# Performance work log

Measured on AMD Instinct MI355X. Metric: run time of the kernel, lower is better.

## Reference

```python
import jax, jax.numpy as jnp
from jax import lax
import numpy as np

D_MODEL = 1024
BATCH = 2
SEQ = 8192
DEPTH = 2

N_MIXERS = 2
N_HEADS = 16
HEAD_DIM = D_MODEL // N_HEADS
N_KV_GROUPS = 2
HEADS_PER_GROUP = N_HEADS // N_KV_GROUPS
KV_DIM = N_KV_GROUPS * HEAD_DIM
N_BRANCH = 3
CMP_STRIDE = 16
CMP_BLOCK = 2 * CMP_STRIDE
CMP_HIDDEN = 256
SEL_BLOCK = 64
SEL_TOPK = 16
WINDOW = 512
Q_BLOCK = 128
ROPE_THETA = 10000.0
IN_SIZES = (D_MODEL,) + (KV_DIM,) * 6 + (N_BRANCH * N_HEADS,)
IN_COLS = sum(IN_SIZES)
POOL_WINDOWS = (2, 4, 8, 16)
N_POOL_GROUPS = len(POOL_WINDOWS)
POOL_GROUP_DIM = D_MODEL // N_POOL_GROUPS
D_FF = 2816
CONV_WIDTH = 3
NORM_EPS = 1e-6
NEG_INF = -1e30
FORCE_BONUS = 1e4


def rmsnorm(x, g):
    xf = x.astype(jnp.float32)
    y = xf * lax.rsqrt(jnp.mean(xf * xf, axis=-1, keepdims=True) + NORM_EPS)
    return (y * g.astype(jnp.float32)).astype(x.dtype)


def rope_tables(pos):
    inv = 1.0 / (ROPE_THETA ** (jnp.arange(0, HEAD_DIM, 2, dtype=jnp.float32) / HEAD_DIM))
    ang = pos.astype(jnp.float32)[:, None] * inv[None, :]
    return jnp.cos(ang), jnp.sin(ang)


def apply_rope(a, cos, sin):
    a1, a2 = jnp.split(a.astype(jnp.float32), 2, axis=-1)
    c, s = cos[:, None, :], sin[:, None, :]
    return jnp.concatenate([a1 * c - a2 * s, a1 * s + a2 * c], axis=-1).astype(a.dtype)


def masked_softmax(s, mask):
    s = jnp.where(mask, s.astype(jnp.float32), NEG_INF)
    return jax.nn.softmax(s, axis=-1) * jnp.any(mask, axis=-1, keepdims=True)


def compress_blocks(a, pos_emb, w1, b1, w2, b2):
    B, T, G, dh = a.shape
    c = a.reshape(B, T // CMP_STRIDE, CMP_STRIDE, G, dh)
    blocks = jnp.concatenate([c[:, :-1], c[:, 1:]], axis=2) + pos_emb[:, None, :]
    flat = blocks.transpose(0, 1, 3, 2, 4).reshape(B, T // CMP_STRIDE - 1, G, CMP_BLOCK * dh)
    return jax.nn.gelu(flat @ w1 + b1) @ w2 + b2


def cmp_sel_overlap(n_cmp, n_blk):
    j = np.arange(n_cmp)[:, None]
    s = np.arange(n_blk)[None, :]
    lo = np.maximum(j * CMP_STRIDE, s * SEL_BLOCK)
    hi = np.minimum(j * CMP_STRIDE + CMP_BLOCK, (s + 1) * SEL_BLOCK)
    return jnp.asarray(np.clip(hi - lo, 0, None) / CMP_BLOCK, dtype=jnp.float32)


def gather_blocks(blocks, sel):
    return jax.vmap(jax.vmap(lambda bl, idx: bl[idx]))(blocks, sel)


def nsa_mixer(h, w_in, ck_pos, ck_w1, ck_b1, ck_w2, ck_b2,
              cv_pos, cv_w1, cv_b1, cv_w2, cv_b2, w_out):
    B, T, _ = h.shape
    G, HG, dh = N_KV_GROUPS, HEADS_PER_GROUP, HEAD_DIM
    n_cmp = T // CMP_STRIDE - 1
    n_blk = T // SEL_BLOCK
    n_sel = min(SEL_TOPK, n_blk)
    n_chunks = T // Q_BLOCK
    scale = HEAD_DIM ** -0.5
    split_at = [int(v) for v in np.cumsum(IN_SIZES)[:-1]]
    q, k_c, v_c, k_s, v_s, k_w, v_w, g_logit = jnp.split(h @ w_in, split_at, axis=-1)
    q = q.reshape(B, T, N_HEADS, dh)
    k_c, v_c, k_s, v_s, k_w, v_w = [a.reshape(B, T, G, dh) for a in (k_c, v_c, k_s, v_s, k_w, v_w)]
    cos, sin = rope_tables(jnp.arange(T))
    q = apply_rope(q, cos, sin)
    k_s = apply_rope(k_s, cos, sin)
    k_w = apply_rope(k_w, cos, sin)
    kc = compress_blocks(k_c, ck_pos, ck_w1, ck_b1, ck_w2, ck_b2)
    vc = compress_blocks(v_c, cv_pos, cv_w1, cv_b1, cv_w2, cv_b2)
    cmp_end = jnp.arange(n_cmp) * CMP_STRIDE + (CMP_BLOCK - 1)
    ccos, csin = rope_tables(cmp_end)
    kc = apply_rope(kc, ccos, csin)
    qg = q.reshape(B, T, G, HG, dh).transpose(0, 2, 3, 1, 4)
    kc = kc.transpose(0, 2, 1, 3)
    vc = vc.transpose(0, 2, 1, 3)
    kb = k_s.transpose(0, 2, 1, 3).reshape(B, G, n_blk, SEL_BLOCK, dh)
    vb = v_s.transpose(0, 2, 1, 3).reshape(B, G, n_blk, SEL_BLOCK, dh)
    pad_w = ((0, 0), (0, 0), (WINDOW, 0), (0, 0))
    kw = jnp.pad(k_w.transpose(0, 2, 1, 3), pad_w)
    vw = jnp.pad(v_w.transpose(0, 2, 1, 3), pad_w)
    gates = jax.nn.sigmoid(g_logit).reshape(B, T, G, HG, N_BRANCH).transpose(0, 2, 3, 1, 4)
    overlap = cmp_sel_overlap(n_cmp, n_blk)
    blk_ids = jnp.arange(n_blk)
    win_off = jnp.arange(Q_BLOCK + WINDOW)
    sel_off = jnp.arange(SEL_BLOCK)

    def chunk(i):
        s0 = i * Q_BLOCK
        t = s0 + jnp.arange(Q_BLOCK)
        qb = lax.dynamic_slice_in_dim(qg, s0, Q_BLOCK, axis=3)
        m_c = cmp_end[None, :] <= t[:, None]
        p_c = masked_softmax(jnp.einsum('bghqd,bgnd->bghqn', qb, kc) * scale, m_c)
        o_c = jnp.einsum('bghqn,bgnd->bghqd', p_c.astype(vc.dtype), vc)
        imp = jnp.einsum('bghqn,ns->bgqs', p_c, overlap)
        cur = t // SEL_BLOCK
        forced = (blk_ids == 0) | (blk_ids == cur[:, None]) | (blk_ids == cur[:, None] - 1)
        score = jnp.where(blk_ids <= cur[:, None], imp + FORCE_BONUS * forced, NEG_INF)
        _, sel = lax.top_k(score, n_sel)
        kg = gather_blocks(kb, sel)
        vg = gather_blocks(vb, sel)
        tok = sel[..., None] * SEL_BLOCK + sel_off
        m_s = (tok <= t[:, None, None]).reshape(B, G, 1, Q_BLOCK, n_sel * SEL_BLOCK)
        s_s = jnp.einsum('bghqd,bgqnkd->bghqnk', qb, kg).reshape(B, G, HG, Q_BLOCK, n_sel * SEL_BLOCK)
        p_s = masked_softmax(s_s * scale, m_s).reshape(B, G, HG, Q_BLOCK, n_sel, SEL_BLOCK)
        o_s = jnp.einsum('bghqnk,bgqnkd->bghqd', p_s.astype(vg.dtype), vg)
        kwb = lax.dynamic_slice_in_dim(kw, s0, Q_BLOCK + WINDOW, axis=2)
        vwb = lax.dynamic_slice_in_dim(vw, s0, Q_BLOCK + WINDOW, axis=2)
        kpos = s0 - WINDOW + win_off
        m_w = (kpos[None, :] <= t[:, None]) & (kpos[None, :] > t[:, None] - WINDOW) & (kpos[None, :] >= 0)
        p_w = masked_softmax(jnp.einsum('bghqd,bgkd->bghqk', qb, kwb) * scale, m_w)
        o_w = jnp.einsum('bghqk,bgkd->bghqd', p_w.astype(vwb.dtype), vwb)
        gb = lax.dynamic_slice_in_dim(gates, s0, Q_BLOCK, axis=3)
        return gb[..., 0:1] * o_c + gb[..., 1:2] * o_s + gb[..., 2:3] * o_w

    o = lax.map(chunk, jnp.arange(n_chunks))
    o = o.transpose(1, 0, 4, 2, 3, 5).reshape(B, T, D_MODEL)
    return o @ w_out


def pool_mixer(h, pool_w, pool_b, pool_scale):
    B, T, _ = h.shape
    hf = h.astype(jnp.float32)
    csum = jnp.pad(jnp.cumsum(hf, axis=1), ((0, 0), (1, 0), (0, 0)))
    count_base = jnp.arange(1, T + 1, dtype=jnp.float32)[:, None]
    outs = []
    for g, w in enumerate(POOL_WINDOWS):
        sl = slice(g * POOL_GROUP_DIM, (g + 1) * POOL_GROUP_DIM)
        c = csum[..., sl]
        lag = jnp.pad(c, ((0, 0), (w - 1, 0), (0, 0)))[:, :T]
        count = jnp.minimum(count_base, float(w))
        outs.append((c[:, 1:] - lag) / count - hf[..., sl])
    pooled = jnp.stack(outs, axis=2)
    y = jnp.einsum('btgc,gcd->btgd', pooled, pool_w.astype(jnp.float32)) + pool_b
    return (y.reshape(B, T, D_MODEL) * pool_scale).astype(h.dtype)


def conv_ffn(h, w_up, conv_w, conv_b, w_down):
    u = h @ w_up
    T = u.shape[1]
    up = jnp.pad(u, ((0, 0), (CONV_WIDTH - 1, 0), (0, 0)))
    conv = sum(conv_w[k] * up[:, k:k + T] for k in range(CONV_WIDTH)) + conv_b
    gate, val = jnp.split(conv, 2, axis=-1)
    return (jax.nn.silu(gate) * val) @ w_down


def setup_inputs(seed: int = 0) -> dict:
    key = jax.random.key(seed)
    ks = iter(jax.random.split(key, 40))
    f32 = jnp.float32

    def w(shape, fan_in):
        return jax.random.normal(next(ks), shape, f32) * (fan_in ** -0.5)

    def gain(n):
        return 1.0 + 0.02 * jax.random.normal(next(ks), (n,), f32)

    def bias(shape):
        return 0.01 * jax.random.normal(next(ks), shape, f32)

    def ffn_params():
        return (gain(D_MODEL), w((D_MODEL, 2 * D_FF), D_MODEL),
                w((CONV_WIDTH, 2 * D_FF), CONV_WIDTH), bias((2 * D_FF,)),
                w((D_FF, D_MODEL), D_FF))

    x = jax.random.normal(next(ks), (BATCH, SEQ, D_MODEL), f32)
    norm_mix_0 = gain(D_MODEL)
    nsa_w_in = w((D_MODEL, IN_COLS), D_MODEL)
    cmp_k_pos = 0.02 * jax.random.normal(next(ks), (CMP_BLOCK, HEAD_DIM), f32)
    cmp_k_w1 = w((CMP_BLOCK * HEAD_DIM, CMP_HIDDEN), CMP_BLOCK * HEAD_DIM)
    cmp_k_b1 = bias((CMP_HIDDEN,))
    cmp_k_w2 = w((CMP_HIDDEN, HEAD_DIM), CMP_HIDDEN)
    cmp_k_b2 = bias((HEAD_DIM,))
    cmp_v_pos = 0.02 * jax.random.normal(next(ks), (CMP_BLOCK, HEAD_DIM), f32)
    cmp_v_w1 = w((CMP_BLOCK * HEAD_DIM, CMP_HIDDEN), CMP_BLOCK * HEAD_DIM)
    cmp_v_b1 = bias((CMP_HIDDEN,))
    cmp_v_w2 = w((CMP_HIDDEN, HEAD_DIM), CMP_HIDDEN)
    cmp_v_b2 = bias((HEAD_DIM,))
    nsa_w_out = w((D_MODEL, D_MODEL), D_MODEL)
    norm_ffn_0, ffn_up_0, ffn_conv_w_0, ffn_conv_b_0, ffn_down_0 = ffn_params()
    norm_mix_1 = gain(D_MODEL)
    pool_w = w((N_POOL_GROUPS, POOL_GROUP_DIM, POOL_GROUP_DIM), POOL_GROUP_DIM)
    pool_b = bias((N_POOL_GROUPS, POOL_GROUP_DIM))
    pool_scale = 1.0 + 0.1 * jax.random.normal(next(ks), (D_MODEL,), f32)
    norm_ffn_1, ffn_up_1, ffn_conv_w_1, ffn_conv_b_1, ffn_down_1 = ffn_params()
    norm_final = gain(D_MODEL)
    return {
        'x': x, 'norm_mix_0': norm_mix_0, 'nsa_w_in': nsa_w_in,
        'cmp_k_pos': cmp_k_pos, 'cmp_k_w1': cmp_k_w1, 'cmp_k_b1': cmp_k_b1,
        'cmp_k_w2': cmp_k_w2, 'cmp_k_b2': cmp_k_b2,
        'cmp_v_pos': cmp_v_pos, 'cmp_v_w1': cmp_v_w1, 'cmp_v_b1': cmp_v_b1,
        'cmp_v_w2': cmp_v_w2, 'cmp_v_b2': cmp_v_b2, 'nsa_w_out': nsa_w_out,
        'norm_ffn_0': norm_ffn_0, 'ffn_up_0': ffn_up_0, 'ffn_conv_w_0': ffn_conv_w_0,
        'ffn_conv_b_0': ffn_conv_b_0, 'ffn_down_0': ffn_down_0,
        'norm_mix_1': norm_mix_1, 'pool_w': pool_w, 'pool_b': pool_b, 'pool_scale': pool_scale,
        'norm_ffn_1': norm_ffn_1, 'ffn_up_1': ffn_up_1, 'ffn_conv_w_1': ffn_conv_w_1,
        'ffn_conv_b_1': ffn_conv_b_1, 'ffn_down_1': ffn_down_1, 'norm_final': norm_final,
    }


def reference(x, norm_mix_0, nsa_w_in, cmp_k_pos, cmp_k_w1, cmp_k_b1, cmp_k_w2, cmp_k_b2,
              cmp_v_pos, cmp_v_w1, cmp_v_b1, cmp_v_w2, cmp_v_b2, nsa_w_out,
              norm_ffn_0, ffn_up_0, ffn_conv_w_0, ffn_conv_b_0, ffn_down_0,
              norm_mix_1, pool_w, pool_b, pool_scale,
              norm_ffn_1, ffn_up_1, ffn_conv_w_1, ffn_conv_b_1, ffn_down_1, norm_final):
    mixers = [
        lambda h: nsa_mixer(h, nsa_w_in, cmp_k_pos, cmp_k_w1, cmp_k_b1, cmp_k_w2, cmp_k_b2,
# ... rest of the reference not shown
```

## Files before the change

kernel.hip:

```cpp
#include <hip/hip_runtime.h>
#include <hip/hip_cooperative_groups.h>
#include <cstdio>
#include <cstdint>
namespace cg = cooperative_groups;

#define LAS __attribute__((address_space(3)))
typedef unsigned short bf16_t;
typedef short bf16x8 __attribute__((ext_vector_type(8)));
typedef short s16x4 __attribute__((ext_vector_type(4)));
typedef float f32x4 __attribute__((ext_vector_type(4)));
typedef unsigned u32x4 __attribute__((ext_vector_type(4)));
typedef unsigned u32x2 __attribute__((ext_vector_type(2)));

constexpr int T = 8192, D = 1024, M = 16384, FF = 2816, UP = 5632, NIN = 2048;
constexpr float EPS = 1e-6f;
constexpr float QSCALE = 0.125f * 1.4426950408889634f;
constexpr size_t MiB = 1u << 20;
constexpr size_t WS_ROPE = 1 * MiB;
constexpr size_t WS_SSP = 3 * MiB;
constexpr size_t WS_C1P = 4 * MiB;
constexpr size_t WS_RSTD = 4 * MiB + 256 * 1024;
constexpr size_t WS_HB = 5 * MiB;
constexpr size_t WS_FB = 8 * MiB;
constexpr size_t WS_GATE = 11 * MiB;
constexpr size_t WS_WIN = 16 * MiB, WS_WOUT = 20 * MiB, WS_WUP0 = 22 * MiB, WS_WUP1 = 33 * MiB, WS_WDN0 = 44 * MiB, WS_WDN1 = 50 * MiB;
constexpr size_t WS_WPOOL = 56 * MiB, WS_WC1K = 57 * MiB, WS_WC1V = 58 * MiB, WS_WC2K = 59 * MiB, WS_WC2V = 59 * MiB + 512 * 1024;
constexpr size_t WS_XB = 64 * MiB;
constexpr size_t WS_Q = 96 * MiB;
constexpr size_t WS_KC = 128 * MiB, WS_VC = 132 * MiB, WS_KS = 136 * MiB, WS_VST = 140 * MiB, WS_KW = 144 * MiB, WS_VWT = 148 * MiB;
constexpr size_t WS_KCC = 152 * MiB, WS_VCT = 153 * MiB, WS_HIDK = 154 * MiB, WS_HIDV = 155 * MiB;
constexpr size_t WS_O = 160 * MiB;
constexpr size_t WS_ACT = 96 * MiB;
constexpr size_t WS_POOLED = 192 * MiB;
constexpr int LDS_RING = 131072, LDS_BYTES = 155648;

__device__ __forceinline__ unsigned cvt_pk_bf16(float lo, float hi) { unsigned r; asm volatile("v_cvt_pk_bf16_f32 %0, %1, %2" : "=v"(r) : "v"(lo), "v"(hi)); return r; }
__device__ __forceinline__ float bf2f(unsigned short b) { return __uint_as_float((unsigned)b << 16); }
__device__ __forceinline__ float ex2(float x) { return __builtin_amdgcn_exp2f(x); }
__device__ __forceinline__ float rcp(float x) { return __builtin_amdgcn_rcpf(x); }
__device__ __forceinline__ float sigmoidf_(float x) { return rcp(1.0f + ex2(-1.4426950408889634f * x)); }
__device__ __forceinline__ void unpk8(const u32x4 v, f32x4& lo, f32x4& hi) { lo = (f32x4){__uint_as_float(v.x << 16), __uint_as_float(v.x & 0xffff0000u), __uint_as_float(v.y << 16), __uint_as_float(v.y & 0xffff0000u)}; hi = (f32x4){__uint_as_float(v.z << 16), __uint_as_float(v.z & 0xffff0000u), __uint_as_float(v.w << 16), __uint_as_float(v.w & 0xffff0000u)}; }
__device__ __forceinline__ int perm8(int a) { return (a & ~31) | (16 * ((a >> 2) & 1) + 4 * ((a >> 3) & 3) + (a & 3)); }
__device__ __forceinline__ int vperm(int kk) { return (kk & 32) | (((kk >> 2) & 3) << 3) | (((kk >> 4) & 1) << 2) | (kk & 3); }
__device__ __forceinline__ int swap45(int a) { return (a & ~48) | (((a >> 4) & 1) << 5) | (((a >> 5) & 1) << 4); }
template <int CTRL> __device__ __forceinline__ float dppf(float x) { return __builtin_bit_cast(float, __builtin_amdgcn_mov_dpp(__builtin_bit_cast(int, x), CTRL, 0xf, 0xf, true)); }
__device__ __forceinline__ float xrow16_max(float x) {
    auto s = __builtin_amdgcn_permlane16_swap(__float_as_uint(x), __float_as_uint(x), false, false); x = fmaxf(__uint_as_float(s[0]), __uint_as_float(s[1]));
    auto t = __builtin_amdgcn_permlane32_swap(__float_as_uint(x), __float_as_uint(x), false, false); return fmaxf(__uint_as_float(t[0]), __uint_as_float(t[1])); }
__device__ __forceinline__ float xrow16_sum(float x) {
    auto s = __builtin_amdgcn_permlane16_swap(__float_as_uint(x), __float_as_uint(x), false, false); x = __uint_as_float(s[0]) + __uint_as_float(s[1]);
    auto t = __builtin_amdgcn_permlane32_swap(__float_as_uint(x), __float_as_uint(x), false, false); return __uint_as_float(t[0]) + __uint_as_float(t[1]); }
__device__ __forceinline__ float sum8(float x) { x += dppf<0xB1>(x); x += dppf<0x4E>(x); x += dppf<0x141>(x); return x; }
#define LDS_WAIT() asm volatile("s_waitcnt lgkmcnt(0)" ::: "memory")
#define WG_BAR() do { asm volatile("s_waitcnt lgkmcnt(0)" ::: "memory"); __builtin_amdgcn_s_barrier(); asm volatile("" ::: "memory"); } while (0)

namespace pg8 {
constexpr int BM = 256, BK = 64, HALF = 128, HTB = HALF * BK * 2, NXCD = 8, WGM = 8;
__host__ __device__ __forceinline__ int lds_byte(int r, int c) { const int st = (r >> 4) * 2 + (c >> 5), rr = r & 15, cc = c & 31, ob = rr * 64 + cc * 2; return st * 1024 + (ob ^ (((ob >> 9) & 1) << 5)); }
__host__ __device__ __forceinline__ void stage_rc(int b, int& R, int& C) { const int st = b / 1024, sb = b % 1024, swz = sb ^ (((sb >> 9) & 1) << 5); R = (st >> 1) * 16 + swz / 64; C = (st & 1) * 32 + (swz % 64) / 2; }
struct Unit { int pm, pn; };
struct Gemm { const bf16_t* A; const bf16_t* Bt; int M, N, K, lda, apn; };
struct StaticOrder {
    int nM, nN, nwg, G, c;
    __device__ void init(int M_, int N_, int G_, int c_) { nM = M_ / BM; nN = N_ / BM; nwg = nM * nN; G = G_; c = c_; }
    __device__ bool next(int i, Unit& u) const {
        const long L = (long)i * G + c; if (L >= nwg) return false;
        int wgid = (int)L; { const int q = nwg / NXCD, r = nwg % NXCD, xcd = wgid % NXCD, off = wgid / NXCD; wgid = (xcd < r ? xcd * (q + 1) : r * (q + 1) + (xcd - r) * q) + off; }
        const int nig = WGM * nN, gid = wgid / nig, fm = gid * WGM, gsz = (nM - fm) < WGM ? (nM - fm) : WGM;
        u.pm = fm + ((wgid % nig) % gsz); u.pn = (wgid % nig) / gsz; return true;
    }
};
template <class Epi>
__device__ __forceinline__ void gemm_phase(LAS unsigned char* lds, LAS unsigned char* ldsx, const Gemm g, const StaticOrder& S, const Epi& E) {
    int tid = threadIdx.x; asm volatile("" : "+v"(tid));
    const int wid = __builtin_amdgcn_readfirstlane(tid >> 6), lane = tid & 63, wr = wid >> 2, wc = wid & 3, fr = lane & 15, fq = lane >> 4;
    const int K = g.K, nt = K / BK;
    unsigned voffA[2], voffB[2];
#pragma unroll
    for (int i = 0; i < 2; ++i) { int R, C; stage_rc(tid * 16 + i * 8192, R, C); voffA[i] = (unsigned)(R * g.lda + C) * 2u; voffB[i] = (unsigned)(R * K + C) * 2u; }
    const size_t kstep = (size_t)(BK * 2);
    const size_t hstepA = (size_t)HALF * g.lda * 2, tstepA = 2 * hstepA, hstepB = (size_t)HALF * K * 2, tstepB = 2 * hstepB;
    const unsigned ldsw = (unsigned)wid * 1024u;
    const int aoff = lds_byte(wr * 64 + fr, fq * 8), boff = lds_byte(wc * 32 + fr, fq * 8);
#define PG8_SA(b, h) (((b) * 2 + (h)) * HTB)
#define PG8_SB(b, h) ((4 + (b) * 2 + (h)) * HTB)
#define PG8_STAGE(bufoff, gbase, voff) do { _Pragma("unroll") for (int _i = 0; _i < 2; ++_i) \
        __builtin_amdgcn_global_load_lds((const unsigned*)((const char*)(gbase) + (voff)[_i]), (LAS unsigned*)(lds + (bufoff) + ldsw + _i * 8192), 16, 0, 0); } while (0)
#define PG8_LDA(dst, b, h) do { _Pragma("unroll") for (int m = 0; m < 4; ++m) _Pragma("unroll") for (int k = 0; k < 2; ++k) dst[m][k] = *(const LAS bf16x8*)(lds + PG8_SA(b, h) + aoff + m * 2048 + k * 1024); } while (0)
#define PG8_LDB(dst, b, h) do { _Pragma("unroll") for (int n = 0; n < 2; ++n) _Pragma("unroll") for (int k = 0; k < 2; ++k) dst[n][k] = *(const LAS bf16x8*)(lds + PG8_SB(b, h) + boff + n * 2048 + k * 1024); } while (0)
#define PG8_MMA(ai, bj, At, Bt) do { __builtin_amdgcn_s_setprio(1); _Pragma("unroll") for (int m = 0; m < 4; ++m) _Pragma("unroll") for (int n = 0; n < 2; ++n) _Pragma("unroll") for (int k = 0; k < 2; ++k) \
        acc[ai][bj][m][n] = __builtin_amdgcn_mfma_f32_16x16x32_bf16(Bt[n][k], At[m][k], acc[ai][bj][m][n], 0, 0, 0); __builtin_amdgcn_s_setprio(0); } while (0)
#define PG8_WAIT_V(n) asm volatile("s_waitcnt vmcnt(" #n ")" ::: "memory")
#define PG8_WAIT_L(n) asm volatile("s_waitcnt lgkmcnt(" #n ")" ::: "memory")
#define PG8_BAR __builtin_amdgcn_s_barrier()
#define PG8_SCHED __builtin_amdgcn_sched_barrier(0)
    Unit cur, nxt; int ui = 0;
    if (!S.next(0, cur)) return;
    f32x4 acc[2][2][4][2];
#pragma unroll
    for (int a = 0; a < 2; ++a)
#pragma unroll
        for (int b = 0; b < 2; ++b)
#pragma unroll
            for (int m = 0; m < 4; ++m)
#pragma unroll
                for (int n = 0; n < 2; ++n) acc[a][b][m][n] = (f32x4){0.f, 0.f, 0.f, 0.f};
    bf16x8 At[4][2], B0[2][2], B1[2][2];
    const char* cA = (const char*)g.A + (size_t)cur.pm * tstepA + (size_t)cur.pn * g.apn; const char* cB = (const char*)g.Bt + (size_t)cur.pn * tstepB;
    PG8_STAGE(PG8_SB(0, 0), cB, voffB); PG8_STAGE(PG8_SB(0, 1), cB + hstepB, voffB); PG8_STAGE(PG8_SA(0, 0), cA, voffA); PG8_STAGE(PG8_SA(0, 1), cA + hstepA, voffA);
    if (wr == 1) PG8_BAR;
    PG8_WAIT_V(2); PG8_BAR;
    PG8_STAGE(PG8_SB(1, 0), cB + kstep, voffB); PG8_STAGE(PG8_SA(1, 0), cA + kstep, voffA); PG8_STAGE(PG8_SB(1, 1), cB + hstepB + kstep, voffB);
    PG8_WAIT_V(6); PG8_BAR;
    for (;;) {
        const bool has_next = S.next(ui + 1, nxt);
        const char* nA = has_next ? (const char*)g.A + (size_t)nxt.pm * tstepA + (size_t)nxt.pn * g.apn : cA; const char* nB = has_next ? (const char*)g.Bt + (size_t)nxt.pn * tstepB : cB;
        for (int t = 0; t < nt; t += 2) {
            const bool last = (t == nt - 2);
            const char* a1 = cA + (size_t)(t + 1) * kstep;
            const char* a2 = last ? nA : cA + (size_t)(t + 2) * kstep; const char* b2 = last ? nB : cB + (size_t)(t + 2) * kstep;
            const char* a3 = a2 + kstep; const char* b3 = b2 + kstep;
            PG8_LDB(B0, 0, 0); PG8_LDB(B1, 0, 1); PG8_SCHED; PG8_LDA(At, 0, 0); PG8_STAGE(PG8_SA(1, 1), a1 + hstepA, voffA);
            PG8_WAIT_V(8); PG8_WAIT_L(0); PG8_BAR; PG8_MMA(0, 0, At, B0); PG8_MMA(0, 1, At, B1); PG8_BAR; PG8_SCHED;
            PG8_LDA(At, 0, 1); PG8_STAGE(PG8_SB(0, 0), b2, voffB); PG8_STAGE(PG8_SB(0, 1), b2 + hstepB, voffB); PG8_STAGE(PG8_SA(0, 0), a2, voffA);
            PG8_WAIT_V(8); PG8_WAIT_L(0); PG8_BAR; PG8_MMA(1, 0, At, B0); PG8_MMA(1, 1, At, B1); PG8_BAR; PG8_SCHED;
            PG8_LDB(B0, 1, 0); PG8_LDB(B1, 1, 1); PG8_SCHED; PG8_LDA(At, 1, 0); PG8_STAGE(PG8_SA(0, 1), a2 + hstepA, voffA);
            PG8_WAIT_V(8); PG8_WAIT_L(0); PG8_BAR; PG8_MMA(0, 0, At, B0); PG8_MMA(0, 1, At, B1); PG8_BAR; PG8_SCHED;
            PG8_LDA(At, 1, 1); PG8_STAGE(PG8_SB(1, 0), b3, voffB); PG8_STAGE(PG8_SB(1, 1), b3 + hstepB, voffB); PG8_STAGE(PG8_SA(1, 0), a3, voffA);
            PG8_WAIT_V(8); PG8_WAIT_L(0); PG8_BAR; PG8_MMA(1, 0, At, B0); PG8_MMA(1, 1, At, B1); PG8_BAR; PG8_SCHED;
        }
        if (wr == 0) PG8_BAR;
        { int t2 = threadIdx.x; asm volatile("" : "+v"(t2));
          E(acc, cur, wr, wc, t2 & 15, (t2 & 63) >> 4, ldsx, t2); }
        if (!has_next) break;
#pragma unroll
        for (int a = 0; a < 2; ++a)
#pragma unroll
            for (int b = 0; b < 2; ++b)
#pragma unroll
                for (int m = 0; m < 4; ++m)
#pragma unroll
                    for (int n = 0; n < 2; ++n) acc[a][b][m][n] = (f32x4){0.f, 0.f, 0.f, 0.f};
        cur = nxt; cA = nA; cB = nB; ++ui;
        if (wr == 1) PG8_BAR;
    }
    PG8_WAIT_V(0);
    PG8_BAR;
#undef PG8_SA
// ... 45 lines not shown
                    if (u.pn < 4) {
                        o1 = o1 * QSCALE; o2 = o2 * QSCALE;
                        bf16_t* p = Q + (size_t)row * 1024 + (u.pn * 4 + hh) * 64 + d0;
                        u32x2 w1; w1.x = cvt_pk_bf16(o1[0], o1[1]); w1.y = cvt_pk_bf16(o1[2], o1[3]); *(u32x2*)p = w1;
                        u32x2 w2; w2.x = cvt_pk_bf16(o2[0], o2[1]); w2.y = cvt_pk_bf16(o2[2], o2[3]); *(u32x2*)(p + 32) = w2;
                    } else {
                        const int gg = hh & 1; const bool isv = hh >= 2;
                        if (!isv) {
                            bf16_t* base = (u.pn == 4) ? KC : (u.pn == 5) ? KS : KW;
                            bf16_t* p = base + ((size_t)(b * 2 + gg) * T + t) * 64 + d0;
                            u32x2 w1; w1.x = cvt_pk_bf16(o1[0], o1[1]); w1.y = cvt_pk_bf16(o1[2], o1[3]); *(u32x2*)p = w1;
                            u32x2 w2; w2.x = cvt_pk_bf16(o2[0], o2[1]); w2.y = cvt_pk_bf16(o2[2], o2[3]); *(u32x2*)(p + 32) = w2;
                        } else if (u.pn == 4) {
                            bf16_t* p = VC + ((size_t)(b * 2 + gg) * T + t) * 64 + d0;
                            u32x2 w1; w1.x = cvt_pk_bf16(o1[0], o1[1]); w1.y = cvt_pk_bf16(o1[2], o1[3]); *(u32x2*)p = w1;
                            u32x2 w2; w2.x = cvt_pk_bf16(o2[0], o2[1]); w2.y = cvt_pk_bf16(o2[2], o2[3]); *(u32x2*)(p + 32) = w2;
                        } else {
                            bf16_t* base = (u.pn == 5) ? VST : VWT;
                            bf16_t* p = base + ((size_t)(b * 2 + gg) * 128 + (t >> 6)) * 4096 + vperm(t & 63);
#pragma unroll
                            for (int j = 0; j < 4; ++j) { p[(d0 + j) * 64] = (bf16_t)(cvt_pk_bf16(o1[j], 0.f) & 0xffff); p[(d0 + 32 + j) * 64] = (bf16_t)(cvt_pk_bf16(o2[j], 0.f) & 0xffff); }
                        }
                    }
                }
                asm volatile("" ::: "memory"); __builtin_amdgcn_sched_barrier(0);
            }
    }
};

struct EpiC1 {
    bf16_t* hid;
    __device__ __forceinline__ void operator()(Acc& acc, const Unit& u, int wr, int wc, int fr, int fq, LAS unsigned char* ldsx, int) const {
        const LAS float* c1 = (const LAS float*)ldsx;
#pragma unroll
        for (int bj = 0; bj < 2; ++bj) {
            const int c0 = 128 * bj + 32 * wc + 8 * fq;
            const f32x4 bA = *(const LAS f32x4*)(c1 + c0), bB = *(const LAS f32x4*)(c1 + c0 + 4);
#pragma unroll
            for (int ai = 0; ai < 2; ++ai)
#pragma unroll
                for (int m = 0; m < 4; ++m) {
                    const int row = u.pm * 256 + ai * 128 + wr * 64 + m * 16 + fr;
                    float v[8];
#pragma unroll
                    for (int e = 0; e < 8; ++e) { const float x = acc[ai][bj][m][e >> 2][e & 3] + ((e >> 2) ? bB[e & 3] : bA[e & 3]); const float y = 0.7978845608028654f * (x + 0.044715f * x * x * x); v[e] = x * sigmoidf_(2.0f * y); }
                    u32x4 w; w.x = cvt_pk_bf16(v[0], v[1]); w.y = cvt_pk_bf16(v[2], v[3]); w.z = cvt_pk_bf16(v[4], v[5]); w.w = cvt_pk_bf16(v[6], v[7]);
                    *(u32x4*)(hid + (size_t)row * 256 + c0) = w;
                    asm volatile("" ::: "memory"); __builtin_amdgcn_sched_barrier(0);
                }
        }
    }
};
struct EpiC2 {
    const float* b2; const float* cosT; const float* sinT; bf16_t* out; int isv;
    __device__ __forceinline__ void operator()(Acc& acc, const Unit& u, int wr, int wc, int fr, int fq, LAS unsigned char*, int) const {
        if (wc >= 2) return;
        const int d0 = 16 * (wc & 1) + 4 * fq;
        const f32x4 bA = *(const f32x4*)(b2 + d0), bB = *(const f32x4*)(b2 + d0 + 32);
#pragma unroll
        for (int ai = 0; ai < 2; ++ai)
#pragma unroll
            for (int m = 0; m < 4; ++m) {
                const int row = u.pm * 256 + ai * 128 + wr * 64 + m * 16 + fr; const int j = row & 511;
                f32x4 a1 = acc[ai][0][m][0] + bA, a2 = acc[ai][0][m][1] + bB;
                if (j == 511) { a1 = (f32x4){0.f, 0.f, 0.f, 0.f}; a2 = a1; }
                if (!isv) {
                    const int pos = (j == 511) ? 0 : 16 * j + 31;
                    const f32x4 cs = *(const f32x4*)(cosT + pos * 32 + d0), sn = *(const f32x4*)(sinT + pos * 32 + d0);
                    const f32x4 o1 = a1 * cs - a2 * sn, o2 = a1 * sn + a2 * cs;
                    bf16_t* p = out + (size_t)row * 64 + d0;
                    u32x2 w1; w1.x = cvt_pk_bf16(o1[0], o1[1]); w1.y = cvt_pk_bf16(o1[2], o1[3]); *(u32x2*)p = w1;
                    u32x2 w2; w2.x = cvt_pk_bf16(o2[0], o2[1]); w2.y = cvt_pk_bf16(o2[2], o2[3]); *(u32x2*)(p + 32) = w2;
                } else {
                    bf16_t* p = out + (size_t)(row >> 6) * 4096 + vperm(row & 63);
#pragma unroll
                    for (int e = 0; e < 4; ++e) { p[(d0 + e) * 64] = (bf16_t)(cvt_pk_bf16(a1[e], 0.f) & 0xffff); p[(d0 + 32 + e) * 64] = (bf16_t)(cvt_pk_bf16(a2[e], 0.f) & 0xffff); }
                }
                asm volatile("" ::: "memory"); __builtin_amdgcn_sched_barrier(0);
            }
    }
};

struct EpiRes {
    const float* xold; float* xnew; bf16_t* xb; float* ssp; const float* pb; const float* ps;
    __device__ __forceinline__ void operator()(Acc& acc, const Unit& u, int wr, int wc, int fr, int fq, LAS unsigned char* ldsx, int tid) const {
#pragma unroll
        for (int ai = 0; ai < 2; ++ai)
#pragma unroll
            for (int m = 0; m < 4; ++m) {
                const int row = u.pm * 256 + ai * 128 + wr * 64 + m * 16 + fr; float ss = 0.f;
#pragma unroll
                for (int bj = 0; bj < 2; ++bj) {
                    const int col = u.pn * 256 + 128 * bj + 32 * wc + 8 * fq; const size_t off = (size_t)row * D + col;
                    f32x4 a0 = acc[ai][bj][m][0], a1 = acc[ai][bj][m][1];
                    if (pb) { a0 = (a0 + *(const f32x4*)(pb + col)) * *(const f32x4*)(ps + col); a1 = (a1 + *(const f32x4*)(pb + col + 4)) * *(const f32x4*)(ps + col + 4); }
                    f32x4 r0, r1; unpk8(*(const u32x4*)(xb + off), r0, r1);
                    const f32x4 x0 = r0 + a0, x1 = r1 + a1;
                    u32x4 w; w.x = cvt_pk_bf16(x0[0], x0[1]); w.y = cvt_pk_bf16(x0[2], x0[3]); w.z = cvt_pk_bf16(x1[0], x1[1]); w.w = cvt_pk_bf16(x1[2], x1[3]);
                    *(u32x4*)(xb + off) = w;
                    ss += (x0[0] * x0[0] + x0[1] * x0[1]) + (x0[2] * x0[2] + x0[3] * x0[3]) + (x1[0] * x1[0] + x1[1] * x1[1]) + (x1[2] * x1[2] + x1[3] * x1[3]);
                    asm volatile("" ::: "memory"); __builtin_amdgcn_sched_barrier(0);
                }
                ss = xrow16_sum(ss);
                if (fq == 0) ((LAS float*)ldsx)[wc * 256 + ai * 128 + wr * 64 + m * 16 + fr] = ss;
            }
        WG_BAR();
        if (tid < 256) { const LAS float* rd = (const LAS float*)ldsx; ssp[(size_t)u.pn * M + u.pm * 256 + tid] = (rd[tid] + rd[256 + tid]) + (rd[512 + tid] + rd[768 + tid]); }
        WG_BAR();
    }
};

struct EpiFinal {
    float* x; const float* gain; float* ssx; unsigned* cnt; const bf16_t* xb;
    __device__ __forceinline__ void operator()(Acc& acc, const Unit& u, int wr, int wc, int fr, int fq, LAS unsigned char* ldsx, int tid) const {
        LAS float* red = (LAS float*)ldsx; LAS float* rsl = (LAS float*)(ldsx + 4096);
#pragma unroll
        for (int ai = 0; ai < 2; ++ai)
#pragma unroll
            for (int m = 0; m < 4; ++m) {
                const int row = u.pm * 256 + ai * 128 + wr * 64 + m * 16 + fr; float ss = 0.f;
#pragma unroll
                for (int bj = 0; bj < 2; ++bj) {
                    const int col = u.pn * 256 + 128 * bj + 32 * wc + 8 * fq; const size_t off = (size_t)row * D + col;
                    f32x4 r0, r1; unpk8(*(const u32x4*)(xb + off), r0, r1);
                    const f32x4 x0 = r0 + acc[ai][bj][m][0], x1 = r1 + acc[ai][bj][m][1];
                    acc[ai][bj][m][0] = x0; acc[ai][bj][m][1] = x1;
                    ss += (x0[0] * x0[0] + x0[1] * x0[1]) + (x0[2] * x0[2] + x0[3] * x0[3]) + (x1[0] * x1[0] + x1[1] * x1[1]) + (x1[2] * x1[2] + x1[3] * x1[3]);
                    asm volatile("" ::: "memory"); __builtin_amdgcn_sched_barrier(0);
                }
                ss = xrow16_sum(ss);
                if (fq == 0) red[wc * 256 + ai * 128 + wr * 64 + m * 16 + fr] = ss;
            }
        WG_BAR();
        if (tid < 256) __hip_atomic_store(ssx + (size_t)u.pn * M + u.pm * 256 + tid, (red[tid] + red[256 + tid]) + (red[512 + tid] + red[768 + tid]), __ATOMIC_RELAXED, __HIP_MEMORY_SCOPE_AGENT);
        asm volatile("s_waitcnt vmcnt(0)" ::: "memory");
        WG_BAR();
        if (tid == 0) {
            unsigned* c = cnt + 64 * u.pm;
            __hip_atomic_fetch_add(c, 1u, __ATOMIC_RELAXED, __HIP_MEMORY_SCOPE_AGENT);
            unsigned spins = 0;
            while (__hip_atomic_load(c, __ATOMIC_RELAXED, __HIP_MEMORY_SCOPE_AGENT) < 4u) { __builtin_amdgcn_s_sleep(2); if (++spins > (1u << 22)) break; }
            __builtin_amdgcn_fence(__ATOMIC_ACQUIRE, "agent");
            asm volatile("s_waitcnt vmcnt(0)" ::: "memory");
        }
        WG_BAR();
        if (tid < 256) {
            const float* p = ssx + u.pm * 256 + tid;
            const float sq = (__hip_atomic_load(p, __ATOMIC_RELAXED, __HIP_MEMORY_SCOPE_AGENT) + __hip_atomic_load(p + M, __ATOMIC_RELAXED, __HIP_MEMORY_SCOPE_AGENT)) +
                             (__hip_atomic_load(p + 2 * M, __ATOMIC_RELAXED, __HIP_MEMORY_SCOPE_AGENT) + __hip_atomic_load(p + 3 * M, __ATOMIC_RELAXED, __HIP_MEMORY_SCOPE_AGENT));
            rsl[tid] = 1.0f / sqrtf(sq * (1.0f / D) + EPS);
        }
        WG_BAR();
#pragma unroll
        for (int ai = 0; ai < 2; ++ai)
#pragma unroll
            for (int m = 0; m < 4; ++m) {
                const int rl = ai * 128 + wr * 64 + m * 16 + fr; const float rs = rsl[rl]; const int row = u.pm * 256 + rl;
#pragma unroll
                for (int bj = 0; bj < 2; ++bj) {
                    const int col = u.pn * 256 + 128 * bj + 32 * wc + 8 * fq; const size_t off = (size_t)row * D + col;
                    *(f32x4*)(x + off) = acc[ai][bj][m][0] * rs * *(const f32x4*)(gain + col); *(f32x4*)(x + off + 4) = acc[ai][bj][m][1] * rs * *(const f32x4*)(gain + col + 4);
                }
                asm volatile("" ::: "memory"); __builtin_amdgcn_sched_barrier(0);
            }
    }
};

struct EpiUp {
    const float* ssp; const float* cw; const float* cb; bf16_t* act; float* HB; float* FB;
    __device__ __forceinline__ void operator()(Acc& acc, const Unit& u, int wr, int wc, int fr, int fq, LAS unsigned char* ldsx, int tid) const {
        LAS float* Hl = (LAS float*)ldsx;
        LAS float* rsl = (LAS float*)(ldsx + 10240);
        const int lane = tid & 63;
        if (tid < 256) { const int row = u.pm * 256 + tid; const float sq = (ssp[row] + ssp[M + row]) + (ssp[2 * M + row] + ssp[3 * M + row]); rsl[tid] = 1.0f / sqrtf(sq * (1.0f / D) + EPS); }
        WG_BAR();
#pragma unroll
        for (int ai = 0; ai < 2; ++ai)
#pragma unroll
            for (int m = 0; m < 4; ++m) {
                const float rs = rsl[ai * 128 + wr * 64 + m * 16 + fr];
#pragma unroll
                for (int bj = 0; bj < 2; ++bj) { acc[ai][bj][m][0] *= rs; acc[ai][bj][m][1] *= rs; }
// ... 548 lines not shown
            const int kv = it >> 7, chunk = (it >> 2) & 31, nb = it & 3; const float* pos = a.in[kv ? 8 : 3]; const float* w1 = a.in[kv ? 9 : 4];
            float s = 0.f;
#pragma unroll 32
            for (int r = 0; r < 64; ++r) { const int rr = chunk * 64 + r; s += pos[rr] * w1[(size_t)rr * 256 + nb * 64 + lane]; }
            c1p[(kv * 32 + chunk) * 256 + nb * 64 + lane] = s;
        }
        asm volatile("s_waitcnt vmcnt(0) lgkmcnt(0)" ::: "memory"); __syncthreads();
    }
    SEAM(0);
    if (IN(1)) {
        pg8::Gemm g{XB, Wt_in, M, NIN, D, D, 0}; pg8::StaticOrder S; S.init(M, NIN, G, bx);
        EpiIn E{rstdv, cosT, sinT, Qb, KC, VC, KS, VST, KW, VWT, gates};
        pg8::gemm_phase(lds, ldsx, g, S, E);
    }
    SEAM(1);
    if (IN(2)) {
        const int tid = threadIdx.x, lane = tid & 63, w = __builtin_amdgcn_readfirstlane(tid >> 6), fr = lane & 15, fq = lane >> 4;
        LAS float* c1s = (LAS float*)lds;
        LAS unsigned char* hidL = lds + 4096;
        for (int i = tid; i < 512; i += 512) { const int kv = i >> 8, n = i & 255; const float* b1 = a.in[kv ? 10 : 5]; float sv = b1[n]; for (int q = 0; q < 32; ++q) sv += c1p[(kv * 32 + q) * 256 + n]; c1s[i] = sv; }
        __syncthreads();
        for (int u = bx; u < 256; u += G) {
            const int kv = u >> 7, r0 = (u & 127) * 16;
            const bf16_t* Ap = (kv ? VC : KC) + (size_t)(r0 + fr) * 1024 + 8 * fq;
            const bf16_t* Bp = Wt_c1 + (size_t)(32 * w + fr) * 2048 + 8 * fq;
            f32x4 h0 = (f32x4){0.f, 0.f, 0.f, 0.f}, h1 = h0;
#pragma unroll 1
            for (int k0 = 0; k0 < 2048; k0 += 256) {
                bf16x8 af[8], b0[8], b1f[8];
#pragma unroll
                for (int q = 0; q < 8; ++q) { af[q] = *(const bf16x8*)(Ap + k0 + 32 * q); b0[q] = *(const bf16x8*)(Bp + k0 + 32 * q); b1f[q] = *(const bf16x8*)(Bp + 16 * 2048 + k0 + 32 * q); }
#pragma unroll
                for (int q = 0; q < 8; ++q) { h0 = __builtin_amdgcn_mfma_f32_16x16x32_bf16(b0[q], af[q], h0, 0, 0, 0); h1 = __builtin_amdgcn_mfma_f32_16x16x32_bf16(b1f[q], af[q], h1, 0, 0, 0); }
            }
            { const int c0 = 32 * w + 8 * fq; float v[8];
#pragma unroll
              for (int e = 0; e < 8; ++e) { const float x = ((e >> 2) ? h1[e & 3] : h0[e & 3]) + c1s[kv * 256 + c0 + e]; const float y = 0.7978845608028654f * (x + 0.044715f * x * x * x); v[e] = x * sigmoidf_(2.0f * y); }
              u32x4 wv; wv.x = cvt_pk_bf16(v[0], v[1]); wv.y = cvt_pk_bf16(v[2], v[3]); wv.z = cvt_pk_bf16(v[4], v[5]); wv.w = cvt_pk_bf16(v[6], v[7]);
              *(LAS u32x4*)(hidL + fr * 528 + c0 * 2) = wv; }
            __syncthreads();
            if (w < 2) {
                const bf16_t* W2 = Wt_c2 + (size_t)(32 * w + fr) * 256 + 8 * fq;
                f32x4 oA = (f32x4){0.f, 0.f, 0.f, 0.f}, oB = oA;
#pragma unroll
                for (int q = 0; q < 8; ++q) {
                    const bf16x8 hf = *(const LAS bf16x8*)(hidL + fr * 528 + (32 * q + 8 * fq) * 2);
                    const bf16x8 wa = *(const bf16x8*)(W2 + 32 * q), wb = *(const bf16x8*)(W2 + 16 * 256 + 32 * q);
                    oA = __builtin_amdgcn_mfma_f32_16x16x32_bf16(wa, hf, oA, 0, 0, 0); oB = __builtin_amdgcn_mfma_f32_16x16x32_bf16(wb, hf, oB, 0, 0, 0);
                }
                const float* b2 = a.in[kv ? 12 : 7]; const int d0 = 16 * w + 4 * fq; const int row = r0 + fr, j = row & 511;
                f32x4 a1 = oA + *(const f32x4*)(b2 + d0), a2 = oB + *(const f32x4*)(b2 + d0 + 32);
                if (j == 511) { a1 = (f32x4){0.f, 0.f, 0.f, 0.f}; a2 = a1; }
                if (!kv) {
                    const int pos = (j == 511) ? 0 : 16 * j + 31;
                    const f32x4 cs = *(const f32x4*)(cosT + pos * 32 + d0), sn = *(const f32x4*)(sinT + pos * 32 + d0);
                    const f32x4 o1 = a1 * cs - a2 * sn, o2 = a1 * sn + a2 * cs;
                    bf16_t* p = KCC + (size_t)row * 64 + d0;
                    u32x2 w1; w1.x = cvt_pk_bf16(o1[0], o1[1]); w1.y = cvt_pk_bf16(o1[2], o1[3]); *(u32x2*)p = w1;
                    u32x2 w2; w2.x = cvt_pk_bf16(o2[0], o2[1]); w2.y = cvt_pk_bf16(o2[2], o2[3]); *(u32x2*)(p + 32) = w2;
                } else {
                    bf16_t* p = VCT + (size_t)(row >> 6) * 4096 + vperm(row & 63);
#pragma unroll
                    for (int e = 0; e < 4; ++e) { p[(d0 + e) * 64] = (bf16_t)(cvt_pk_bf16(a1[e], 0.f) & 0xffff); p[(d0 + 32 + e) * 64] = (bf16_t)(cvt_pk_bf16(a2[e], 0.f) & 0xffff); }
                }
            }
            __syncthreads();
        }
    }
    if (IN(2) && IN(4)) xcd_barrier(xbar);
    if (IN(4)) {
        att::Ctx X{Qb, KCC, VCT, KS, VST, KW, VWT, gates, Ob};
        for (int k = bx; k < 256; k += G) {
            for (int rep = 0; rep < 2; ++rep) { const int uu = rep ? 511 - k : k; const int c = 127 - (uu >> 2), bgi = uu & 3; att::unit(lds, X, bgi >> 1, bgi & 1, c, tid); }
        }
        if (defer) {
            int td = threadIdx.x; asm volatile("" : "+v"(td)); const int dl = td & 63, dw = __builtin_amdgcn_readfirstlane(td >> 6);
            LAS float* scr = (LAS float*)(lds + dw * 16384);
            for (int it = bx * 8 + dw; it < N_DEFER; it += 2048) ffn_weight_item(a, ws, scr, it, dl);
        }
    }
    SEAM(4);
    if (IN(5)) {
        pg8::Gemm g{Ob, Wt_out, M, D, D, D, 0}; pg8::StaticOrder S; S.init(M, D, G, bx);
        EpiRes E{a.in[0], out, XB, ssp, nullptr, nullptr};
        pg8::gemm_phase(lds, ldsx, g, S, E);
    }
    SEAM(5);
#pragma unroll
    for (int L = 0; L < 2; ++L) {
        const int pb = 6 + 5 * L;
        const float* cw = a.in[L ? 25 : 16]; const float* cb = a.in[L ? 26 : 17];
        if (IN(pb)) {
            pg8::Gemm g{XB, (const bf16_t*)(ws + (L ? WS_WUP1 : WS_WUP0)), M, UP, D, D, 0}; pg8::StaticOrder S; S.init(M, UP, G, bx);
            EpiUp E{ssp, cw, cb, ACT, HB, FB};
            pg8::gemm_phase(lds, ldsx, g, S, E);
        }
        SEAM(pb);
        if (IN(pb + 1)) {
            for (int i = bx * 512 + tid; i < 64 * FF; i += G * 512) {
                const int pm = i / FF, cidx = i % FF;
                float hg0 = 0.f, hg1 = 0.f, hv0 = 0.f, hv1 = 0.f;
                if (pm & 31) { const float* h = HB + (size_t)(pm - 1) * 2 * UP; hg0 = h[cidx]; hg1 = h[UP + cidx]; hv0 = h[FF + cidx]; hv1 = h[UP + FF + cidx]; }
                const float* f = FB + (size_t)pm * 2 * UP; const float fg0 = f[cidx], fg1 = f[UP + cidx], fv0 = f[FF + cidx], fv1 = f[UP + FF + cidx];
                const float g0 = cb[cidx] + cw[cidx] * hg0 + cw[UP + cidx] * hg1 + cw[2 * UP + cidx] * fg0;
                const float g1 = cb[cidx] + cw[cidx] * hg1 + cw[UP + cidx] * fg0 + cw[2 * UP + cidx] * fg1;
                const float v0 = cb[FF + cidx] + cw[FF + cidx] * hv0 + cw[UP + FF + cidx] * hv1 + cw[2 * UP + FF + cidx] * fv0;
                const float v1 = cb[FF + cidx] + cw[FF + cidx] * hv1 + cw[UP + FF + cidx] * fv0 + cw[2 * UP + FF + cidx] * fv1;
                ACT[(size_t)(pm * 256) * FF + cidx] = (bf16_t)f2bf(g0 * sigmoidf_(g0) * v0);
                ACT[(size_t)(pm * 256 + 1) * FF + cidx] = (bf16_t)f2bf(g1 * sigmoidf_(g1) * v1);
            }
        }
        SEAM(pb + 1);
        if (IN(pb + 2)) {
            pg8::Gemm g{ACT, (const bf16_t*)(ws + (L ? WS_WDN1 : WS_WDN0)), M, D, FF, FF, 0}; pg8::StaticOrder S; S.init(M, D, G, bx);
            if (L == 1 && G == 256) { EpiFinal E{out, a.in[28], (float*)(ws + WS_SSP + 512 * 1024), (unsigned*)(ws + 16384), XB}; pg8::gemm_phase(lds, ldsx, g, S, E); }
            else { EpiRes E{out, out, XB, ssp, nullptr, nullptr}; pg8::gemm_phase(lds, ldsx, g, S, E); }
        }
        if (!(L == 1 && G == 256)) SEAM(pb + 2);
        if (L == 0) {
            if (IN(9)) {
                LAS float* rsd = (LAS float*)lds;
                const float* gn = a.in[19];
                int tid = threadIdx.x; asm volatile("" : "+v"(tid));
                const int q = tid & 127, strip = tid >> 7, c8 = q * 8, wsz = 2 << (c8 >> 8), t0 = strip * 16;
                const f32x4 gv0 = *(const f32x4*)(gn + c8), gv1 = *(const f32x4*)(gn + c8 + 4);
                for (int tile = bx; tile < 256; tile += G) {
                    const int r0 = tile * 64; const int tb = r0 & (T - 1);
                    __syncthreads();
                    if (tid < 80) { const int rr = r0 - 16 + tid; rsd[tid] = (tb - 16 + tid >= 0) ? row_rstd(ssp, 4, rr) : 0.f; }
                    __syncthreads();
                    const bf16_t* xb0 = XB + (size_t)r0 * D + c8;
#define POOL_H(tl, lo, hi) do { unpk8(*(const u32x4*)(xb0 + (ptrdiff_t)(tl) * D), lo, hi); const float rs_ = rsd[16 + (tl)]; lo = lo * rs_; hi = hi * rs_; } while (0)
                    f32x4 s0 = (f32x4){0.f, 0.f, 0.f, 0.f}, s1 = s0;
                    for (int i = 1; i <= wsz; ++i) { const int tl = t0 - i; if (tb + tl >= 0) { f32x4 a0, a1; POOL_H(tl, a0, a1); s0 += a0; s1 += a1; } }
#pragma unroll 4
                    for (int tl = t0; tl < t0 + 16; ++tl) {
                        f32x4 h0, h1; POOL_H(tl, h0, h1); s0 += h0; s1 += h1;
                        const int td = tl - wsz; if (tb + td >= 0) { f32x4 d0, d1; POOL_H(td, d0, d1); s0 -= d0; s1 -= d1; }
                        const int t = tb + tl; const int cnt = (t + 1 < wsz) ? t + 1 : wsz; const float ic = 1.0f / (float)cnt;
                        const f32x4 p0 = (s0 * ic - h0) * gv0, p1 = (s1 * ic - h1) * gv1;
                        u32x4 wv; wv.x = cvt_pk_bf16(p0[0], p0[1]); wv.y = cvt_pk_bf16(p0[2], p0[3]); wv.z = cvt_pk_bf16(p1[0], p1[1]); wv.w = cvt_pk_bf16(p1[2], p1[3]);
                        *(u32x4*)(POOLED + (size_t)(r0 + tl) * D + c8) = wv;
                    }
#undef POOL_H
                }
                __syncthreads();
            }
            SEAM(9);
            if (IN(10)) {
                pg8::Gemm g{POOLED, Wt_pool, M, D, 256, D, 512}; pg8::StaticOrder S; S.init(M, D, G, bx);
                EpiRes E{out, out, XB, ssp, a.in[21], a.in[22]};
                pg8::gemm_phase(lds, ldsx, g, S, E);
            }
            SEAM(10);
        }
    }
    if (IN(14) && G != 256) {
        int t14 = threadIdx.x; asm volatile("" : "+v"(t14)); const int lane = t14 & 63, wave = __builtin_amdgcn_readfirstlane(t14 >> 6);
        const int gw = bx * 8 + wave, NGW = G * 8; const float* gn = a.in[28];
        for (int m = gw; m < M; m += NGW) {
            const float rs = row_rstd(ssp, 4, m); f32x4* xr = (f32x4*)(out + (size_t)m * D) + lane; const f32x4* gr = (const f32x4*)gn + lane;
            const u32x2* xbr = (const u32x2*)(XB + (size_t)m * D) + lane;
#pragma unroll
            for (int j = 0; j < 4; ++j) { const u32x2 v = xbr[64 * j]; const f32x4 xv = (f32x4){__uint_as_float(v.x << 16), __uint_as_float(v.x & 0xffff0000u), __uint_as_float(v.y << 16), __uint_as_float(v.y & 0xffff0000u)}; xr[64 * j] = xv * rs * gr[64 * j]; }
        }
    }
#undef IN
#undef SEAM
#undef cosT
#undef sinT
#undef ssp
#undef c1p
#undef rstdv
#undef HB
#undef FB
#undef gates
#undef Wt_in
#undef Wt_out
#undef Wt_pool
#undef Wt_c1
#undef Wt_c2
#undef XB
#undef Qb
#undef KC
#undef VC
#undef KS
#undef VST
#undef KW
#undef VWT
#undef KCC
#undef VCT
#undef Ob
#undef ACT
#undef POOLED
}

extern "C" void kernel_launch(void* const* d_in, const int* in_sizes, int n_in, void* d_out, int out_size, void* d_ws, size_t ws_size, hipStream_t stream) {
    static int grid = 0;
    if (grid == 0) {
        int dev = 0, cus = 0, per_cu = 0;
        hipGetDevice(&dev); hipDeviceGetAttribute(&cus, hipDeviceAttributeMultiprocessorCount, dev);
        hipFuncSetAttribute((const void*)mk_fwd, hipFuncAttributeMaxDynamicSharedMemorySize, LDS_BYTES);
        hipOccupancyMaxActiveBlocksPerMultiprocessor(&per_cu, (const void*)mk_fwd, 512, LDS_BYTES);
        if (per_cu < 1) per_cu = 1;
        grid = cus * per_cu; if (grid > 256) grid = 256;
        (void)hipGetLastError();
    }
    Args a{};
    for (int i = 0; i < 29; ++i) a.in[i] = (const float*)d_in[i];
    a.out = (float*)d_out; a.ws = (unsigned char*)d_ws;
    for (int i = 0; i < 32; ++i) a.inv[i] = 1.0f / powf(10000.0f, (float)(2 * i) / 64.0f);
    a.ph_lo = 0; a.ph_hi = 15;
    hipMemsetAsync(d_ws, 0, 65536, stream);
    void* args[] = {&a};
    hipError_t e = hipLaunchCooperativeKernel((const void*)mk_fwd, dim3(grid), dim3(512), args, LDS_BYTES, stream);
    if (e != hipSuccess) fprintf(stderr, "cooperative launch failed: %s (grid %d)\n", hipGetErrorString(e), grid);
}
```

Baseline: 1.352 ms.

## Fuse pooling mixer into pool GEMM tiles and double-buffer residual bf16 copy

The separate pooling phase and its grid-wide seam are removed. Each GEMM work unit now computes its own 256x256 pooled tile just before the pool projection GEMM. Because that tile's rows of XB are read while other units write the residual update, the residual bf16 output goes to a second buffer (XB2) with a separate sum-of-squares slot. Downstream phases are redirected to XB2, and the seam after the layer-0 down GEMM becomes an XCD-local barrier. This removes one global synchronization and one phase launch, at the cost of an extra 32 MiB buffer and pooling work that is now serialized in front of each GEMM tile.

```diff
diff --git a/kernel.hip b/kernel.hip
--- a/kernel.hip
+++ b/kernel.hip
@@ -32,6 +32,7 @@
 constexpr size_t WS_O = 160 * MiB;
 constexpr size_t WS_ACT = 96 * MiB;
 constexpr size_t WS_POOLED = 192 * MiB;
+constexpr size_t WS_XB2 = 224 * MiB;
 constexpr int LDS_RING = 131072, LDS_BYTES = 155648;
 
 __device__ __forceinline__ unsigned cvt_pk_bf16(float lo, float hi) { unsigned r; asm volatile("v_cvt_pk_bf16_f32 %0, %1, %2" : "=v"(r) : "v"(lo), "v"(hi)); return r; }
@@ -62,8 +63,8 @@
 struct Gemm { const bf16_t* A; const bf16_t* Bt; int M, N, K, lda, apn; };
 struct StaticOrder {
     int nM, nN, nwg, G, c;
-    __device__ void init(int M_, int N_, int G_, int c_) { nM = M_ / BM; nN = N_ / BM; nwg = nM * nN; G = G_; c = c_; }
-    __device__ bool next(int i, Unit& u) const {
+    __device__ __forceinline__ void init(int M_, int N_, int G_, int c_) { nM = M_ / BM; nN = N_ / BM; nwg = nM * nN; G = G_; c = c_; }
+    __device__ __forceinline__ bool next(int i, Unit& u) const {
         const long L = (long)i * G + c; if (L >= nwg) return false;
         int wgid = (int)L; { const int q = nwg / NXCD, r = nwg % NXCD, xcd = wgid % NXCD, off = wgid / NXCD; wgid = (xcd < r ? xcd * (q + 1) : r * (q + 1) + (xcd - r) * q) + off; }
         const int nig = WGM * nN, gid = wgid / nig, fm = gid * WGM, gsz = (nM - fm) < WGM ? (nM - fm) : WGM;
@@ -275,7 +276,7 @@
 };
 
 struct EpiRes {
-    const float* xold; float* xnew; bf16_t* xb; float* ssp; const float* pb; const float* ps;
+    const float* xold; float* xnew; const bf16_t* xb; float* ssp; const float* pb; const float* ps; bf16_t* xbo;
     __device__ __forceinline__ void operator()(Acc& acc, const Unit& u, int wr, int wc, int fr, int fq, LAS unsigned char* ldsx, int tid) const {
 #pragma unroll
         for (int ai = 0; ai < 2; ++ai)
@@ -290,7 +291,7 @@
                     f32x4 r0, r1; unpk8(*(const u32x4*)(xb + off), r0, r1);
                     const f32x4 x0 = r0 + a0, x1 = r1 + a1;
                     u32x4 w; w.x = cvt_pk_bf16(x0[0], x0[1]); w.y = cvt_pk_bf16(x0[2], x0[3]); w.z = cvt_pk_bf16(x1[0], x1[1]); w.w = cvt_pk_bf16(x1[2], x1[3]);
-                    *(u32x4*)(xb + off) = w;
+                    *(u32x4*)(xbo + off) = w;
                     ss += (x0[0] * x0[0] + x0[1] * x0[1]) + (x0[2] * x0[2] + x0[3] * x0[3]) + (x1[0] * x1[0] + x1[1] * x1[1]) + (x1[2] * x1[2] + x1[3] * x1[3]);
                     asm volatile("" ::: "memory"); __builtin_amdgcn_sched_barrier(0);
                 }
@@ -1005,7 +1006,7 @@
     SEAM(4);
     if (IN(5)) {
         pg8::Gemm g{Ob, Wt_out, M, D, D, D, 0}; pg8::StaticOrder S; S.init(M, D, G, bx);
-        EpiRes E{a.in[0], out, XB, ssp, nullptr, nullptr};
+        EpiRes E{a.in[0], out, XB, ssp, nullptr, nullptr, XB};
         pg8::gemm_phase(lds, ldsx, g, S, E);
     }
     SEAM(5);
@@ -1014,8 +1015,8 @@
         const int pb = 6 + 5 * L;
         const float* cw = a.in[L ? 25 : 16]; const float* cb = a.in[L ? 26 : 17];
         if (IN(pb)) {
-            pg8::Gemm g{XB, (const bf16_t*)(ws + (L ? WS_WUP1 : WS_WUP0)), M, UP, D, D, 0}; pg8::StaticOrder S; S.init(M, UP, G, bx);
-            EpiUp E{ssp, cw, cb, ACT, HB, FB};
+            pg8::Gemm g{(const bf16_t*)(ws + (L ? WS_XB2 : WS_XB)), (const bf16_t*)(ws + (L ? WS_WUP1 : WS_WUP0)), M, UP, D, D, 0}; pg8::StaticOrder S; S.init(M, UP, G, bx);
+            EpiUp E{L ? ssp + 4 * M : ssp, cw, cb, ACT, HB, FB};
             pg8::gemm_phase(lds, ldsx, g, S, E);
         }
         SEAM(pb);
@@ -1036,43 +1037,44 @@
         SEAM(pb + 1);
         if (IN(pb + 2)) {
             pg8::Gemm g{ACT, (const bf16_t*)(ws + (L ? WS_WDN1 : WS_WDN0)), M, D, FF, FF, 0}; pg8::StaticOrder S; S.init(M, D, G, bx);
-            if (L == 1 && G == 256) { EpiFinal E{out, a.in[28], (float*)(ws + WS_SSP + 512 * 1024), (unsigned*)(ws + 16384), XB}; pg8::gemm_phase(lds, ldsx, g, S, E); }
-            else { EpiRes E{out, out, XB, ssp, nullptr, nullptr}; pg8::gemm_phase(lds, ldsx, g, S, E); }
-        }
-        if (!(L == 1 && G == 256)) SEAM(pb + 2);
+            bf16_t* XBL = (bf16_t*)(ws + (L ? WS_XB2 : WS_XB));
+            if (L == 1 && G == 256) { EpiFinal E{out, a.in[28], (float*)(ws + WS_SSP + 512 * 1024), (unsigned*)(ws + 16384), XBL}; pg8::gemm_phase(lds, ldsx, g, S, E); }
+            else { EpiRes E{out, out, XBL, ssp, nullptr, nullptr, XBL}; pg8::gemm_phase(lds, ldsx, g, S, E); }
+        }
+        if (!(L == 1 && G == 256)) { if (IN(pb + 2)) xcd_barrier(xbar); }
         if (L == 0) {
-            if (IN(9)) {
-                LAS float* rsd = (LAS float*)lds;
-                const float* gn = a.in[19];
-                int tid = threadIdx.x; asm volatile("" : "+v"(tid));
-                const int q = tid & 127, strip = tid >> 7, c8 = q * 8, wsz = 2 << (c8 >> 8), t0 = strip * 16;
-                const f32x4 gv0 = *(const f32x4*)(gn + c8), gv1 = *(const f32x4*)(gn + c8 + 4);
-                for (int tile = bx; tile < 256; tile += G) {
-                    const int r0 = tile * 64; const int tb = r0 & (T - 1);
-                    __syncthreads();
-                    if (tid < 80) { const int rr = r0 - 16 + tid; rsd[tid] = (tb - 16 + tid >= 0) ? row_rstd(ssp, 4, rr) : 0.f; }
-                    __syncthreads();
-                    const bf16_t* xb0 = XB + (size_t)r0 * D + c8;
-#define POOL_H(tl, lo, hi) do { unpk8(*(const u32x4*)(xb0 + (ptrdiff_t)(tl) * D), lo, hi); const float rs_ = rsd[16 + (tl)]; lo = lo * rs_; hi = hi * rs_; } while (0)
-                    f32x4 s0 = (f32x4){0.f, 0.f, 0.f, 0.f}, s1 = s0;
-                    for (int i = 1; i <= wsz; ++i) { const int tl = t0 - i; if (tb + tl >= 0) { f32x4 a0, a1; POOL_H(tl, a0, a1); s0 += a0; s1 += a1; } }
-#pragma unroll 4
-                    for (int tl = t0; tl < t0 + 16; ++tl) {
-                        f32x4 h0, h1; POOL_H(tl, h0, h1); s0 += h0; s1 += h1;
-                        const int td = tl - wsz; if (tb + td >= 0) { f32x4 d0, d1; POOL_H(td, d0, d1); s0 -= d0; s1 -= d1; }
-                        const int t = tb + tl; const int cnt = (t + 1 < wsz) ? t + 1 : wsz; const float ic = 1.0f / (float)cnt;
-                        const f32x4 p0 = (s0 * ic - h0) * gv0, p1 = (s1 * ic - h1) * gv1;
-                        u32x4 wv; wv.x = cvt_pk_bf16(p0[0], p0[1]); wv.y = cvt_pk_bf16(p0[2], p0[3]); wv.z = cvt_pk_bf16(p1[0], p1[1]); wv.w = cvt_pk_bf16(p1[2], p1[3]);
-                        *(u32x4*)(POOLED + (size_t)(r0 + tl) * D + c8) = wv;
-                    }
-#undef POOL_H
-                }
-                __syncthreads();
-            }
-            SEAM(9);
             if (IN(10)) {
                 pg8::Gemm g{POOLED, Wt_pool, M, D, 256, D, 512}; pg8::StaticOrder S; S.init(M, D, G, bx);
-                EpiRes E{out, out, XB, ssp, a.in[21], a.in[22]};
+                {
+                    LAS float* rsd = (LAS float*)lds;
+                    const float* gn = a.in[19];
+                    int tid = threadIdx.x; asm volatile("" : "+v"(tid));
+                    pg8::Unit pu;
+                    for (int ui = 0; S.next(ui, pu); ++ui) {
+                        const int r0 = pu.pm * 256, tb = r0 & (T - 1), wsz = 2 << pu.pn;
+                        const int c8 = pu.pn * 256 + (tid & 31) * 8, t0 = (tid >> 5) * 16;
+                        const f32x4 gv0 = *(const f32x4*)(gn + c8), gv1 = *(const f32x4*)(gn + c8 + 4);
+                        __syncthreads();
+                        if (tid < 272) { const int rr = r0 - 16 + tid; rsd[tid] = (tb - 16 + tid >= 0) ? row_rstd(ssp, 4, rr) : 0.f; }
+                        __syncthreads();
+                        const bf16_t* xb0 = XB + (size_t)r0 * D + c8;
+#define POOL_H(tl, lo, hi) do { unpk8(*(const u32x4*)(xb0 + (ptrdiff_t)(tl) * D), lo, hi); const float rs_ = rsd[16 + (tl)]; lo = lo * rs_; hi = hi * rs_; } while (0)
+                        f32x4 s0 = (f32x4){0.f, 0.f, 0.f, 0.f}, s1 = s0;
+                        for (int i = 1; i <= wsz; ++i) { const int tl = t0 - i; if (tb + tl >= 0) { f32x4 a0, a1; POOL_H(tl, a0, a1); s0 += a0; s1 += a1; } }
+#pragma unroll 4
+                        for (int tl = t0; tl < t0 + 16; ++tl) {
+                            f32x4 h0, h1; POOL_H(tl, h0, h1); s0 += h0; s1 += h1;
+                            const int td = tl - wsz; if (tb + td >= 0) { f32x4 d0, d1; POOL_H(td, d0, d1); s0 -= d0; s1 -= d1; }
+                            const int t = tb + tl; const int cnt = (t + 1 < wsz) ? t + 1 : wsz; const float ic = 1.0f / (float)cnt;
+                            const f32x4 p0 = (s0 * ic - h0) * gv0, p1 = (s1 * ic - h1) * gv1;
+                            u32x4 wv; wv.x = cvt_pk_bf16(p0[0], p0[1]); wv.y = cvt_pk_bf16(p0[2], p0[3]); wv.z = cvt_pk_bf16(p1[0], p1[1]); wv.w = cvt_pk_bf16(p1[2], p1[3]);
+                            *(u32x4*)(POOLED + (size_t)(r0 + tl) * D + c8) = wv;
+                        }
+#undef POOL_H
+                    }
+                    asm volatile("s_waitcnt vmcnt(0)" ::: "memory"); __syncthreads();
+                }
+                EpiRes E{out, out, XB, ssp + 4 * M, a.in[21], a.in[22], (bf16_t*)(ws + WS_XB2)};
                 pg8::gemm_phase(lds, ldsx, g, S, E);
             }
             SEAM(10);
@@ -1083,7 +1085,7 @@
         const int gw = bx * 8 + wave, NGW = G * 8; const float* gn = a.in[28];
         for (int m = gw; m < M; m += NGW) {
             const float rs = row_rstd(ssp, 4, m); f32x4* xr = (f32x4*)(out + (size_t)m * D) + lane; const f32x4* gr = (const f32x4*)gn + lane;
-            const u32x2* xbr = (const u32x2*)(XB + (size_t)m * D) + lane;
+            const u32x2* xbr = (const u32x2*)(ws + WS_XB2) + (size_t)m * (D / 4) + lane;
 #pragma unroll
             for (int j = 0; j < 4; ++j) { const u32x2 v = xbr[64 * j]; const f32x4 xv = (f32x4){__uint_as_float(v.x << 16), __uint_as_float(v.x & 0xffff0000u), __uint_as_float(v.y << 16), __uint_as_float(v.y & 0xffff0000u)}; xr[64 * j] = xv * rs * gr[64 * j]; }
         }
```

Measured after the change: 1.347 ms. About the same (-0.3%).
